# Kernel tuning notes

Hardware: AMD Instinct MI355X
Metric: run time of the kernel (lower is better)

The kernel has to match this reference:

```python
"""Hybrid conditioned decoder block: parallel S5 state-space heads + multi-head latent attention heads
(Hymba-style head groups sharing one input projection and one output projection), followed by a
squared-ReLU MLP; adaLN shift/scale/gate conditioning from a per-sequence vector c on every sub-layer.

Inputs:
  x          (BATCH, SEQ, D_MODEL) float32   residual stream
  c          (BATCH, D_MODEL)      float32   per-sequence conditioning vector
  positions  (BATCH, SEQ)          int32     absolute positions for rotary keys/queries
  per-layer parameters stacked on a leading DEPTH axis, plus final-norm parameters.
Output:
  (BATCH, SEQ, D_MODEL) float32
"""
import math
import jax, jax.numpy as jnp
from jax import lax

D_MODEL = 1024
BATCH = 16
SEQ = 4096
DEPTH = 1

D_MIX = D_MODEL
D_SSM = D_MIX // 2
SSM_GROUP = 16
N_SSM_GROUPS = D_SSM // SSM_GROUP
SSM_STATE = 64
D_ATTN = D_MIX - D_SSM
N_HEADS = 8
QK_NOPE = 64
QK_ROPE = 32
V_HEAD = D_ATTN // N_HEADS
Q_LORA = 384
KV_LORA = 256
IN_COLS = D_SSM + Q_LORA + KV_LORA + QK_ROPE
D_FF = 4 * D_MODEL
ROPE_BASE = 10000.0
Q_BLOCK = 128
EPS = 1e-6
DT_MIN = 1e-3
DT_MAX = 1e-1
N_MOD = 6


def rmsnorm(x, g):
    xf = x.astype(jnp.float32)
    y = xf * lax.rsqrt(jnp.mean(xf * xf, axis=-1, keepdims=True) + EPS)
    return (y * g.astype(jnp.float32)).astype(x.dtype)


def rope_tables(positions):
    inv_freq = ROPE_BASE ** (-jnp.arange(0, QK_ROPE, 2, dtype=jnp.float32) / QK_ROPE)
    ang = positions.astype(jnp.float32)[..., None] * inv_freq
    return jnp.cos(ang), jnp.sin(ang)


def apply_rope(x, cos, sin):
    xf = x.astype(jnp.float32)
    x1, x2 = jnp.split(xf, 2, axis=-1)
    out = jnp.concatenate([x1 * cos - x2 * sin, x1 * sin + x2 * cos], axis=-1)
    return out.astype(x.dtype)


def s5_mixer(u, lam_re, lam_im, b_re, b_im, c_re, c_im, d, log_dt, w_glu):
    """u: (B, S, D_SSM) -> (B, S, D_SSM). Groups of 16 channels drive one 64-dim complex diagonal state."""
    f32 = jnp.float32
    bsz, seq, _ = u.shape
    uf = u.astype(f32).reshape(bsz, seq, N_SSM_GROUPS, SSM_GROUP)
    lam = lax.complex(lam_re.astype(f32), lam_im.astype(f32))
    dt = jnp.exp(log_dt.astype(f32))[:, None]
    lam_bar = jnp.exp(lam * dt)
    b = lax.complex(b_re.astype(f32), b_im.astype(f32))
    b_bar = ((lam_bar - 1.0) / lam)[..., None] * b
    bu = jnp.einsum("bsgh,gph->bsgp", uf, b_bar)
    a = jnp.broadcast_to(lam_bar, (1, seq) + lam_bar.shape)

    def combine(left, right):
        a_l, b_l = left
        a_r, b_r = right
        return a_r * a_l, a_r * b_l + b_r

    _, states = lax.associative_scan(combine, (a, bu), axis=1)
    y = (jnp.einsum("bsgp,ghp->bsgh", jnp.real(states), c_re.astype(f32))
         - jnp.einsum("bsgp,ghp->bsgh", jnp.imag(states), c_im.astype(f32))
         + d.astype(f32) * uf)
    y = jax.nn.gelu(y).reshape(bsz, seq, D_SSM).astype(u.dtype)
    z = y @ w_glu
    return z[..., :D_SSM] * jax.nn.sigmoid(z[..., D_SSM:])


def causal_block_attention(q_nope, q_rope, k_nope, k_rope, v):
    """q_nope (B,S,H,dn), q_rope (B,S,H,dr), k_nope (B,S,H,dn), k_rope (B,S,dr) shared, v (B,S,H,dv)."""
    bsz, seq = q_nope.shape[:2]
    n_blocks = seq // Q_BLOCK
    scale = (QK_NOPE + QK_ROPE) ** -0.5
    key_pos = jnp.arange(seq)

    def one_block(i):
        start = i * Q_BLOCK
        qn = lax.dynamic_slice_in_dim(q_nope, start, Q_BLOCK, axis=1)
        qr = lax.dynamic_slice_in_dim(q_rope, start, Q_BLOCK, axis=1)
        s = (jnp.einsum("bqhd,bkhd->bhqk", qn, k_nope)
             + jnp.einsum("bqhr,bkr->bhqk", qr, k_rope)).astype(jnp.float32) * scale
        q_pos = start + jnp.arange(Q_BLOCK)
        mask = key_pos[None, :] <= q_pos[:, None]
        s = jnp.where(mask, s, -jnp.inf)
        p = jax.nn.softmax(s, axis=-1).astype(v.dtype)
        return jnp.einsum("bhqk,bkhd->bqhd", p, v)

    out = lax.map(one_block, jnp.arange(n_blocks))
    return out.transpose(1, 0, 2, 3, 4).reshape(bsz, seq, N_HEADS, V_HEAD)


def mla_mixer(q_lat, kv_lat, k_rope, cos, sin, q_norm_g, w_uq, kv_norm_g, w_ukv):
    """Latent attention: q_lat (B,S,Q_LORA), kv_lat (B,S,KV_LORA), k_rope (B,S,QK_ROPE) -> (B,S,D_ATTN)."""
    bsz, seq, _ = q_lat.shape
    q = (rmsnorm(q_lat, q_norm_g) @ w_uq).reshape(bsz, seq, N_HEADS, QK_NOPE + QK_ROPE)
    kv = (rmsnorm(kv_lat, kv_norm_g) @ w_ukv).reshape(bsz, seq, N_HEADS, QK_NOPE + V_HEAD)
    q_nope, q_rope = q[..., :QK_NOPE], q[..., QK_NOPE:]
    k_nope, v = kv[..., :QK_NOPE], kv[..., QK_NOPE:]
    q_rope = apply_rope(q_rope, cos[:, :, None, :], sin[:, :, None, :])
    k_rope = apply_rope(k_rope, cos, sin)
    out = causal_block_attention(q_nope, q_rope, k_nope, k_rope, v)
    return out.reshape(bsz, seq, D_ATTN)


def setup_inputs(seed: int = 0) -> dict:
    key = jax.random.key(seed)
    ks = jax.random.split(key, 32)
    f32 = jnp.float32
    L = DEPTH

    def nrm(k, shape, scale):
        return jax.random.normal(k, shape, f32) * scale

    def gain(k, shape):
        return 1.0 + 0.02 * jax.random.normal(k, shape, f32)

    x = jax.random.normal(ks[0], (BATCH, SEQ, D_MODEL), f32)
    c = jax.random.normal(ks[1], (BATCH, D_MODEL), f32)
    offset = jax.random.randint(ks[2], (BATCH, 1), 0, 2048, dtype=jnp.int32)
    positions = offset + jnp.arange(SEQ, dtype=jnp.int32)[None, :]

    n_idx = jnp.arange(SSM_STATE, dtype=f32)
    lam_re = -0.5 * jnp.exp(0.01 * jax.random.normal(ks[3], (L, N_SSM_GROUPS, SSM_STATE), f32))
    lam_im = math.pi * n_idx + 0.01 * jax.random.normal(ks[4], (L, N_SSM_GROUPS, SSM_STATE), f32)
    log_dt = jax.random.uniform(ks[5], (L, N_SSM_GROUPS), f32, math.log(DT_MIN), math.log(DT_MAX))

    return {
        "x": x,
        "c": c,
        "positions": positions,
        "ada_w": nrm(ks[6], (L, D_MODEL, N_MOD * D_MODEL), 0.5 * D_MODEL ** -0.5),
        "ada_b": nrm(ks[7], (L, N_MOD * D_MODEL), 0.02),
        "norm1_g": gain(ks[8], (L, D_MODEL)),
        "w_in": nrm(ks[9], (L, D_MODEL, IN_COLS), D_MODEL ** -0.5),
        "ssm_lambda_re": lam_re,
        "ssm_lambda_im": lam_im,
        "ssm_b_re": nrm(ks[10], (L, N_SSM_GROUPS, SSM_STATE, SSM_GROUP), (2 * SSM_GROUP) ** -0.5),
        "ssm_b_im": nrm(ks[11], (L, N_SSM_GROUPS, SSM_STATE, SSM_GROUP), (2 * SSM_GROUP) ** -0.5),
        "ssm_c_re": nrm(ks[12], (L, N_SSM_GROUPS, SSM_GROUP, SSM_STATE), (2 * SSM_STATE) ** -0.5),
        "ssm_c_im": nrm(ks[13], (L, N_SSM_GROUPS, SSM_GROUP, SSM_STATE), (2 * SSM_STATE) ** -0.5),
        "ssm_d": nrm(ks[14], (L, N_SSM_GROUPS, SSM_GROUP), 1.0),
        "ssm_log_dt": log_dt,
        "w_glu": nrm(ks[15], (L, D_SSM, 2 * D_SSM), D_SSM ** -0.5),
        "q_norm_g": gain(ks[16], (L, Q_LORA)),
        "w_uq": nrm(ks[17], (L, Q_LORA, N_HEADS * (QK_NOPE + QK_ROPE)), Q_LORA ** -0.5),
        "kv_norm_g": gain(ks[18], (L, KV_LORA)),
        "w_ukv": nrm(ks[19], (L, KV_LORA, N_HEADS * (QK_NOPE + V_HEAD)), KV_LORA ** -0.5),
        "ssm_out_g": gain(ks[20], (L, D_SSM)),
        "attn_out_g": gain(ks[21], (L, D_ATTN)),
        "w_out": nrm(ks[22], (L, D_MIX, D_MODEL), D_MIX ** -0.5),
        "norm2_g": gain(ks[23], (L, D_MODEL)),
        "w_ff1": nrm(ks[24], (L, D_MODEL, D_FF), D_MODEL ** -0.5),
        "w_ff2": nrm(ks[25], (L, D_FF, D_MODEL), D_FF ** -0.5),
        "final_ada_w": nrm(ks[26], (D_MODEL, 2 * D_MODEL), 0.5 * D_MODEL ** -0.5),
        "final_ada_b": nrm(ks[27], (2 * D_MODEL,), 0.02),
        "final_norm_g": gain(ks[28], (D_MODEL,)),
    }


def reference(x, c, positions, ada_w, ada_b, norm1_g, w_in, ssm_lambda_re, ssm_lambda_im,
              ssm_b_re, ssm_b_im, ssm_c_re, ssm_c_im, ssm_d, ssm_log_dt, w_glu,
              q_norm_g, w_uq, kv_norm_g, w_ukv, ssm_out_g, attn_out_g, w_out,
              norm2_g, w_ff1, w_ff2, final_ada_w, final_ada_b, final_norm_g):
    cond = jax.nn.silu(c)
    cos, sin = rope_tables(positions)
    s1 = D_SSM
    s2 = s1 + Q_LORA
    s3 = s2 + KV_LORA
    for l in range(DEPTH):
        mod = (cond @ ada_w[l] + ada_b[l])[:, None, :]
        shift1, scale1, gate1, shift2, scale2, gate2 = jnp.split(mod, N_MOD, axis=-1)

        h = rmsnorm(x, norm1_g[l]) * (1.0 + scale1) + shift1
        proj = h @ w_in[l]
        u = proj[..., :s1]
        q_lat = proj[..., s1:s2]
        kv_lat = proj[..., s2:s3]
        k_rope = proj[..., s3:]
        y_ssm = s5_mixer(u, ssm_lambda_re[l], ssm_lambda_im[l], ssm_b_re[l], ssm_b_im[l],
                         ssm_c_re[l], ssm_c_im[l], ssm_d[l], ssm_log_dt[l], w_glu[l])
        y_attn = mla_mixer(q_lat, kv_lat, k_rope, cos, sin, q_norm_g[l], w_uq[l],
                           kv_norm_g[l], w_ukv[l])
        y = jnp.concatenate([rmsnorm(y_ssm, ssm_out_g[l]), rmsnorm(y_attn, attn_out_g[l])], axis=-1)
        x = x + gate1 * (y @ w_out[l])

        h = rmsnorm(x, norm2_g[l]) * (1.0 + scale2) + shift2
        ff = jnp.square(jax.nn.relu(h @ w_ff1[l])) @ w_ff2[l]
        x = x + gate2 * ff

    fmod = (cond @ final_ada_w + final_ada_b)[:, None, :]
    fshift, fscale = jnp.split(fmod, 2, axis=-1)
    return rmsnorm(x, final_norm_g) * (1.0 + fscale) + fshift
```

## Files before the change

kernel.hip:

```cpp
#include <hip/hip_runtime.h>
#include <hip/hip_cooperative_groups.h>
#include <stdint.h>
#include <cstdio>
namespace cg = cooperative_groups;

#ifndef ONE_LAUNCH
#define ONE_LAUNCH 1
#endif

typedef unsigned short bf16;
typedef __attribute__((ext_vector_type(8))) short bf16x8;
typedef __attribute__((ext_vector_type(4))) float f32x4;
typedef __attribute__((ext_vector_type(16))) float f32x16;

#define NT 512
#define HSMEM (73728 + 1024)
#define SMEM_BYTES (2 * HSMEM)
#define LAS __attribute__((address_space(3)))
#define EPSN 1e-6f
#define QSCALE (0.10206207261596577f * 1.4426950408889634f)

struct P {
  const float *x, *c; const int* pos;
  const float *ada_w, *ada_b, *norm1_g, *w_in, *lam_re, *lam_im, *b_re, *b_im, *c_re, *c_im, *ssm_d, *log_dt,
// ... 193 lines not shown
#pragma unroll
            for (int r = 0; r < 4; ++r) {
              int row = row0 + r, b = row >> 12, s = row & 4095;
              float sc = rs[rl0 + r] * QSCALE;
              float x1 = acc[mt][nt][r] * sc, x2 = acc[mt][nt < 3 ? nt + 1 : nt][r] * sc;
              float2 cs = p.cs[(size_t)row * 16 + lr];
              bf16* qp = p.Q + ((size_t)((b * 8 + hq) * 4096 + s)) * 96;
              qp[64 + lr] = f2bf(x1 * cs.x - x2 * cs.y);
              qp[80 + lr] = f2bf(x1 * cs.y + x2 * cs.x);
            }
          }
        }
      } else if (EPI == EPI_KV) {
        const int hk = cb >> 7, d0 = cb & 127;
        const int b = row0 >> 12, s0 = row0 & 4095;
        if (d0 < 64) {
#pragma unroll
          for (int r = 0; r < 4; ++r)
            p.Kc[((size_t)((b * 8 + hk) * 4096 + s0 + r)) * 96 + d0 + lr] = f2bf(acc[mt][nt][r] * rs[rl0 + r]);
        } else {
          uint2 v;
          v.x = pack2(acc[mt][nt][0] * rs[rl0 + 0], acc[mt][nt][1] * rs[rl0 + 1]);
          v.y = pack2(acc[mt][nt][2] * rs[rl0 + 2], acc[mt][nt][3] * rs[rl0 + 3]);
          *(uint2*)(p.Vt + ((size_t)((b * 8 + hk) * 64 + (d0 - 64) + lr)) * 4096 + s0) = v;
        }
      } else if (EPI == EPI_S) {
#pragma unroll
        for (int r = 0; r < 4; ++r) ((float*)smem)[(rl0 + r) * 129 + col] = acc[mt][nt][r];
      } else if (EPI == EPI_Y) {
        const float dd = p.ssm_d[g * 16 + lr];
        const int j = cb >> 4;
#pragma unroll
        for (int r = 0; r < 4; ++r) {
          int row = row0 + r, b = row >> 6, c = row & 63;
          float u = bf2f(p.Ag[((size_t)(g * 1024 + row)) * 1152 + col]);
          float y = gelu_tanh(acc[mt][nt][r] + dd * u);
          p.ygelu[((size_t)(b * 4096 + c * 64 + j)) * 512 + g * 16 + lr] = f2bf(y);
        }
      } else if (EPI == EPI_GLU) {
        if ((nt & 1) == 0) {
          const int oc = (cb >> 5) * 16 + lr;
#pragma unroll
          for (int r = 0; r < 4; ++r) {
            float v = acc[mt][nt][r] * sigmoidf(acc[mt][(nt & 1) == 0 ? nt + 1 : nt][r]);
            p.ycat[(size_t)(row0 + r) * 1024 + oc] = f2bf(v);
          }
        }
      } else if (EPI == EPI_OUT) {
#pragma unroll
        for (int r = 0; r < 4; ++r) {
          int row = row0 + r, b = row >> 12;
          size_t o = (size_t)row * 1024 + col;
          p.out[o] = p.x[o] + p.mod[b * 8192 + 2048 + col] * acc[mt][nt][r] * rs[128 + rl0 + r];
        }
      } else if (EPI == EPI_FF1) {
#pragma unroll
        for (int r = 0; r < 4; ++r) {
          float v = fmaxf(acc[mt][nt][r], 0.f);
          p.hid[(size_t)(row0 + r) * 4096 + col] = f2bf(v * v);
        }
      } else if (EPI == EPI_FF2) {
#pragma unroll
        for (int r = 0; r < 4; ++r) {
          int row = row0 + r, b = row >> 12;
          size_t o = (size_t)row * 1024 + col;
          p.out[o] = p.out[o] + p.mod[b * 8192 + 5120 + col] * acc[mt][nt][r];
        }
      }
    }
  }
  if (PRE != 0) __syncthreads();
}

__device__ __forceinline__ int lds_byte(int r, int c) {
  int st = (r >> 4) * 2 + (c >> 5), rr = r & 15, cc = c & 31, ob = rr * 64 + cc * 2;
  return st * 1024 + (ob ^ (((ob >> 9) & 1) << 5));
}
__device__ __forceinline__ void stage_rc(int b, int& R, int& C) {
  int st = b / 1024, sb = b % 1024, swz = sb ^ (((sb >> 9) & 1) << 5);
  R = (st >> 1) * 16 + swz / 64;
  C = (st & 1) * 32 + (swz % 64) / 2;
}

template <int CTRL>
__device__ __forceinline__ float dpp_f(float v) {
  return __int_as_float(__builtin_amdgcn_update_dpp(0, __float_as_int(v), CTRL, 0xf, 0xf, false));
}
__device__ __forceinline__ float row16_sum(float v) {
  v += dpp_f<0xB1>(v);
  v += dpp_f<0x4E>(v);
  v += dpp_f<0x124>(v);
  v += dpp_f<0x128>(v);
  return v;
}
__device__ __forceinline__ float xhalf_sum(float x) {
  typedef __attribute__((ext_vector_type(2))) unsigned u2_t;
  const unsigned xi = __float_as_uint(x);
  u2_t r = __builtin_amdgcn_permlane32_swap(xi, xi, false, false);
  return __uint_as_float(r[0]) + __uint_as_float(r[1]);
}
#define RS_OFF 139264
#define STB_PITCH 272
#define STF_PITCH 260
#define KST_PITCH 136
#define VT_OFF 69632
#define VT_PITCH 264

typedef __attribute__((ext_vector_type(2))) unsigned u32x2;
typedef __attribute__((ext_vector_type(4))) unsigned u32x4;
__device__ __forceinline__ void lds_st2(LAS bf16* q, uint2 v) { u32x2 w; w[0] = v.x; w[1] = v.y; *(LAS u32x2*)q = w; }
__device__ __forceinline__ void lds_st4f(LAS float* q, float4 v) { f32x4 w; w[0] = v.x; w[1] = v.y; w[2] = v.z; w[3] = v.w; *(LAS f32x4*)q = w; }
__device__ __forceinline__ uint4 lds_ld4(LAS bf16* q) { u32x4 w = *(LAS u32x4*)q; return make_uint4(w[0], w[1], w[2], w[3]); }
__device__ __forceinline__ float4 lds_ld4f(LAS float* q) { f32x4 w = *(LAS f32x4*)q; return make_float4(w[0], w[1], w[2], w[3]); }

#define EPI_BAR asm volatile("s_waitcnt lgkmcnt(0)\n\ts_barrier" ::: "memory")
template <int EPI>
__device__ __forceinline__ void epi256(const P& p, f32x4 (&acc)[2][2][4][2], int brow, int bcol, LAS unsigned char* lds) {
  const int tid = otid(), wid = __builtin_amdgcn_readfirstlane(tid >> 6), lane = tid & 63, wr = wid >> 2,
            wc = wid & 3, fr = lane & 15, fq = lane >> 4;
  LAS bf16* stb = (LAS bf16*)lds;
  LAS float* stf = (LAS float*)lds;

  if (EPI == EPI_OUT || EPI == EPI_FF2) {
    const float* src = (EPI == EPI_OUT) ? p.x : p.out;
    const int goff = (EPI == EPI_OUT) ? 2048 : 5120;
    const int c4 = (tid & 63) * 4, col = bcol + c4, bb = brow >> 12, rw = tid >> 6;
    const float4 g4 = *(const float4*)(p.mod + bb * 8192 + goff + col);
    float4 n4 = make_float4(0.f, 0.f, 0.f, 0.f);
    if (EPI == EPI_OUT) {
      const float4 ng = *(const float4*)(p.norm2_g + col);
      const float4 sc2 = *(const float4*)(p.mod + bb * 8192 + 4096 + col);
      n4 = make_float4(ng.x * (1.f + sc2.x), ng.y * (1.f + sc2.y), ng.z * (1.f + sc2.z), ng.w * (1.f + sc2.w));
    }
#pragma unroll
    for (int ai = 0; ai < 2; ++ai) {
      float4 xp[16];
#pragma unroll
      for (int i = 0; i < 16; ++i) xp[i] = ld_nt4(src + (size_t)(brow + ai * 128 + i * 8 + rw) * 1024 + col);
#pragma unroll
      for (int m = 0; m < 4; ++m) {
        const int rl = wr * 64 + m * 16 + fr;
        float sc = 1.f;
        if (EPI == EPI_OUT) sc = rsqrtf(((LAS float*)(lds + RS_OFF))[ai * 128 + rl] * (1.f / 512.f) + EPSN);
#pragma unroll
        for (int bj = 0; bj < 2; ++bj)
#pragma unroll
          for (int n = 0; n < 2; ++n) {
            const int cl = bj * 128 + wc * 32 + n * 16 + fq * 4;
            f32x4 v = acc[ai][bj][m][n];
            lds_st4f(stf + rl * STF_PITCH + cl, make_float4(v[0] * sc, v[1] * sc, v[2] * sc, v[3] * sc));
          }
      }
      EPI_BAR;
#pragma unroll
      for (int i = 0; i < 16; ++i) {
        const int row = i * 8 + rw;
        float4 v = lds_ld4f(stf + row * STF_PITCH + c4);
        const int grow = brow + ai * 128 + row;
        const float4 x4 = xp[i];
        const float y0 = x4.x + g4.x * v.x, y1 = x4.y + g4.y * v.y, y2 = x4.z + g4.z * v.z, y3 = x4.w + g4.w * v.w;
        st_nt4(p.out + (size_t)grow * 1024 + col, make_float4(y0, y1, y2, y3));
        if (EPI == EPI_OUT) {
          *(uint2*)(p.hbuf + (size_t)grow * 1024 + col) = make_uint2(pack2(y0 * n4.x, y1 * n4.y), pack2(y2 * n4.z, y3 * n4.w));
          float ss = y0 * y0 + y1 * y1 + y2 * y2 + y3 * y3;
          ss = row16_sum(ss); ss += __shfl_xor(ss, 16); ss = xhalf_sum(ss);
          if ((tid & 63) == 0) atomicAdd(p.rss_x + grow, ss);
        }
      }
      EPI_BAR;
    }
    return;
  }

#pragma unroll
  for (int ai = 0; ai < 2; ++ai)
#pragma unroll
    for (int m = 0; m < 4; ++m) {
      const int rl = ai * 128 + wr * 64 + m * 16 + fr;
      const int row = brow + rl;
      float rsv = 1.f;
      LAS float* rsl = (LAS float*)(lds + RS_OFF);
      if (EPI == EPI_FF1) rsv = rsqrtf(rsl[rl] * (1.f / 1024.f) + EPSN);
      if (EPI == EPI_Q) rsv = rsqrtf(rsl[rl] * (1.f / 384.f) + EPSN) * QSCALE;
      if (EPI == EPI_KV) rsv = rsqrtf(rsl[rl] * (1.f / 256.f) + EPSN);
#pragma unroll
      for (int bj = 0; bj < 2; ++bj)
#pragma unroll
        for (int n = 0; n < 2; ++n) {
          const int cl = bj * 128 + wc * 32 + n * 16 + fq * 4;
          const int cb = bcol + bj * 128 + wc * 32 + n * 16;
          const f32x4 v = acc[ai][bj][m][n];
          const f32x4 vn = acc[ai][bj][m][1];
          if (EPI == EPI_FF1) {
            const float4 bi = lds_ld4f((LAS float*)(lds + RS_OFF + 1024) + cl);
            float a0 = fmaxf(v[0] * rsv + bi.x, 0.f), a1 = fmaxf(v[1] * rsv + bi.y, 0.f);
            float a2 = fmaxf(v[2] * rsv + bi.z, 0.f), a3 = fmaxf(v[3] * rsv + bi.w, 0.f);
            lds_st2(stb + rl * STB_PITCH + cl, make_uint2(pack2(a0 * a0, a1 * a1), pack2(a2 * a2, a3 * a3)));
          } else if (EPI == EPI_GLU) {
            if (n == 0) {
              const int oc = bj * 64 + wc * 16 + fq * 4;
              lds_st2(stb + rl * STB_PITCH + oc, make_uint2(pack2(v[0] * sigmoidf(vn[0]), v[1] * sigmoidf(vn[1])),
                             pack2(v[2] * sigmoidf(vn[2]), v[3] * sigmoidf(vn[3]))));
            }
          } else if (EPI == EPI_KV) {
            if (wc < 2) {
              lds_st2(stb + rl * KST_PITCH + bj * 64 + wc * 32 + n * 16 + fq * 4, make_uint2(pack2(v[0] * rsv, v[1] * rsv), pack2(v[2] * rsv, v[3] * rsv)));
            } else {
              LAS bf16* vt = (LAS bf16*)(lds + VT_OFF) + (bj * 64 + (wc - 2) * 32 + n * 16 + fq * 4) * VT_PITCH + rl;
              vt[0] = f2bf(v[0] * rsv); vt[VT_PITCH] = f2bf(v[1] * rsv);
              vt[2 * VT_PITCH] = f2bf(v[2] * rsv); vt[3 * VT_PITCH] = f2bf(v[3] * rsv);
            }
          } else if (EPI == EPI_Q) {
            const int hq = cb / 96, d0 = cb - hq * 96;
            if (d0 < 64) {
              lds_st2(stb + rl * STB_PITCH + cl, make_uint2(pack2(v[0] * rsv, v[1] * rsv), pack2(v[2] * rsv, v[3] * rsv)));
            } else if (d0 == 64) {
              if (n == 0) {
                const float4 c01 = *(const float4*)(p.cs + (size_t)row * 16 + fq * 4);
                const float4 c23 = *(const float4*)(p.cs + (size_t)row * 16 + fq * 4 + 2);
                float x10 = v[0] * rsv, x11 = v[1] * rsv, x12 = v[2] * rsv, x13 = v[3] * rsv;
                float x20 = vn[0] * rsv, x21 = vn[1] * rsv, x22 = vn[2] * rsv, x23 = vn[3] * rsv;
                lds_st2(stb + rl * STB_PITCH + cl, make_uint2(pack2(x10 * c01.x - x20 * c01.y, x11 * c01.z - x21 * c01.w),
                               pack2(x12 * c23.x - x22 * c23.y, x13 * c23.z - x23 * c23.w)));
                lds_st2(stb + rl * STB_PITCH + cl + 16, make_uint2(pack2(x10 * c01.y + x20 * c01.x, x11 * c01.w + x21 * c01.z),
                               pack2(x12 * c23.y + x22 * c23.x, x13 * c23.w + x23 * c23.z)));
              }
            }
          } else if (EPI == EPI_INPROJ) {
            if (cb < 1152) {
              lds_st2(stb + rl * STB_PITCH + cl, make_uint2(pack2(v[0], v[1]), pack2(v[2], v[3])));
            } else if (cb == 1152) {
              if (n == 0) {
                const float4 c01 = *(const float4*)(p.cs + (size_t)row * 16 + fq * 4);
                const float4 c23 = *(const float4*)(p.cs + (size_t)row * 16 + fq * 4 + 2);
                lds_st2(stb + rl * STB_PITCH + cl,
                        make_uint2(pack2(v[0] * c01.x - vn[0] * c01.y, v[1] * c01.z - vn[1] * c01.w),
                                   pack2(v[2] * c23.x - vn[2] * c23.y, v[3] * c23.z - vn[3] * c23.w)));
                lds_st2(stb + rl * STB_PITCH + cl + 16,
                        make_uint2(pack2(v[0] * c01.y + vn[0] * c01.x, v[1] * c01.w + vn[1] * c01.z),
                                   pack2(v[2] * c23.y + vn[2] * c23.x, v[3] * c23.w + vn[3] * c23.z)));
              }
            }
          }
        }
    }
  EPI_BAR;

  if (EPI == EPI_FF1) {
#pragma unroll
    for (int i = 0; i < 16; ++i) {
      const int chunk = i * 512 + tid, row = chunk >> 5, c8 = (chunk & 31) * 8;
      uint4 v = lds_ld4(stb + row * STB_PITCH + c8);
      u32x4 vv; vv[0] = v.x; vv[1] = v.y; vv[2] = v.z; vv[3] = v.w;
      __builtin_nontemporal_store(vv, (u32x4*)(p.hid + (size_t)(brow + row) * 4096 + bcol + c8));
    }
  } else if (EPI == EPI_GLU) {
#pragma unroll
    for (int i = 0; i < 8; ++i) {
      const int chunk = i * 512 + tid, row = chunk >> 4, c8 = (chunk & 15) * 8;
      uint4 v = lds_ld4(stb + row * STB_PITCH + c8);
      *(uint4*)(p.ycat + (size_t)(brow + row) * 1024 + (bcol >> 1) + c8) = v;
      float ss = sq2(v.x) + sq2(v.y) + sq2(v.z) + sq2(v.w);
      ss = row16_sum(ss);
      if ((tid & 15) == 0) atomicAdd(p.rss_s + brow + row, ss);
    }
  } else if (EPI == EPI_KV) {
    const int b = brow >> 12, s0 = brow & 4095, h0 = bcol >> 7;
#pragma unroll
    for (int i = 0; i < 8; ++i) {
      const int chunk = i * 512 + tid, row = chunk >> 4, c8 = (chunk & 15) * 8;
      uint4 v = lds_ld4(stb + row * KST_PITCH + c8);
      *(uint4*)(p.Kc + ((size_t)((b * 8 + h0 + (c8 >> 6)) * 4096 + s0 + row)) * 96 + (c8 & 63)) = v;
    }
#pragma unroll
    for (int i = 0; i < 8; ++i) {
      const int chunk = i * 512 + tid, vrow = chunk >> 5, s8 = (chunk & 31) * 8;
      uint4 v = lds_ld4((LAS bf16*)(lds + VT_OFF) + vrow * VT_PITCH + s8);
      *(uint4*)(p.Vt + ((size_t)((b * 8 + h0 + (vrow >> 6)) * 64 + (vrow & 63))) * 4096 + s0 + s8) = v;
    }
  } else if (EPI == EPI_Q) {
    const int b = brow >> 12, s0 = brow & 4095;
#pragma unroll
    for (int i = 0; i < 16; ++i) {
      const int chunk = i * 512 + tid, row = chunk >> 5, c8 = (chunk & 31) * 8;
      uint4 v = lds_ld4(stb + row * STB_PITCH + c8);
      const int cg = bcol + c8, hq = cg / 96, d = cg - hq * 96;
      *(uint4*)(p.Q + ((size_t)((b * 8 + hq) * 4096 + s0 + row)) * 96 + d) = v;
    }
  } else if (EPI == EPI_INPROJ) {
    if (bcol < 512) {
      const int b = brow >> 12, c0 = (brow & 4095) >> 6, g0 = bcol >> 4;
#pragma unroll
      for (int i = 0; i < 16; ++i) {
        const int q = i * 512 + tid, hh = q & 1, j = (q >> 1) & 63, cl = (q >> 7) & 3, gl = q >> 9;
        uint4 v = lds_ld4(stb + (cl * 64 + j) * STB_PITCH + gl * 16 + hh * 8);
        *(uint4*)(p.Ag + ((size_t)((g0 + gl) * 1024 + b * 64 + c0 + cl)) * 1152 + j * 16 + hh * 8) = v;
      }
    } else {
#pragma unroll
      for (int i = 0; i < 16; ++i) {
        const int chunk = i * 512 + tid, row = chunk >> 5, c8 = (chunk & 31) * 8;
        const int cg = bcol + c8;
        float ss = 0.f;
        if (cg >= 1152 && cg < 1184) {
          uint4 v = lds_ld4(stb + row * STB_PITCH + c8);
          const int grow = brow + row, bq = grow >> 12, sq = grow & 4095;
#pragma unroll
          for (int h = 0; h < 8; ++h)
            *(uint4*)(p.Kc + ((size_t)((bq * 8 + h) * 4096 + sq)) * 96 + 64 + (cg - 1152)) = v;
        }
        if (cg < 1152) {
          uint4 v = lds_ld4(stb + row * STB_PITCH + c8);
          if (cg < 896) *(uint4*)(p.qlat + (size_t)(brow + row) * 384 + (cg - 512)) = v;
          else *(uint4*)(p.kvlat + (size_t)(brow + row) * 256 + (cg - 896)) = v;
          ss = sq2(v.x) + sq2(v.y) + sq2(v.z) + sq2(v.w);
        }
        ss = row16_sum(ss);
        if ((tid & 15) == 0 && cg < 1152) atomicAdd((cg < 896 ? p.rss_q : p.rss_kv) + brow + row, ss);
      }
    }
  }
  EPI_BAR;
}

template <int EPI, int PRE>
__device__ __forceinline__ void gemm256(const P& p, const bf16* __restrict__ A, int lda, const bf16* __restrict__ Bt,
                                        int ldb, int K, int brow, int bcol, LAS unsigned char* lds) {
  const int tid = otid(), wid = __builtin_amdgcn_readfirstlane(tid >> 6), lane = tid & 63, wr = wid >> 2,
            wc = wid & 3, fr = lane & 15, fq = lane >> 4;
  const int nt = K / 64;
  if (EPI == EPI_Q || EPI == EPI_KV || EPI == EPI_FF1 || EPI == EPI_OUT) {
    const float* r0 = (EPI == EPI_Q) ? p.rss_q : (EPI == EPI_KV) ? p.rss_kv : (EPI == EPI_FF1) ? p.rss_x : p.rss_a;
    if (wid < 4) {
      __builtin_amdgcn_global_load_lds((const unsigned*)(r0 + brow + wid * 64 + lane), (LAS unsigned*)(lds + RS_OFF + wid * 256), 4, 0, 0);
    } else if (EPI == EPI_OUT) {
      __builtin_amdgcn_global_load_lds((const unsigned*)(p.rss_s + brow + (wid - 4) * 64 + lane), (LAS unsigned*)(lds + RS_OFF + 1024 + (wid - 4) * 256), 4, 0, 0);
    } else if (EPI == EPI_FF1) {
      __builtin_amdgcn_global_load_lds((const unsigned*)(p.biasff + (brow >> 12) * 4096 + bcol + (wid - 4) * 64 + lane), (LAS unsigned*)(lds + RS_OFF + 1024 + (wid - 4) * 256), 4, 0, 0);
    }
  }
  int R0, C0, R1, C1;
  stage_rc(tid * 16, R0, C0);
  stage_rc(tid * 16 + 8192, R1, C1);
  const unsigned voA0 = (unsigned)(R0 * lda + C0) * 2u, voA1 = (unsigned)(R1 * lda + C1) * 2u;
  const unsigned voB0 = (unsigned)(R0 * ldb + C0) * 2u, voB1 = (unsigned)(R1 * ldb + C1) * 2u;
  const char* Abase = (const char*)(A + (size_t)brow * lda);
  const char* Bbase = (const char*)(Bt + (size_t)bcol * ldb);
  const size_t ahalf = (size_t)128 * lda * 2, bhalf = (size_t)128 * ldb * 2;
  const unsigned ldsw = (unsigned)wid * 1024u;
  const int aoff = lds_byte(wr * 64 + fr, fq * 8), boff = lds_byte(wc * 32 + fr, fq * 8);
#define G_SA(b, h) (((b) * 2 + (h)) * 16384)
#define G_SB(b, h) ((4 + (b) * 2 + (h)) * 16384)
#define G_STA(b, h, kt) do { const char* gb_ = Abase + (h) * ahalf + (size_t)(kt) * 128; \
    __builtin_amdgcn_global_load_lds((const unsigned*)(gb_ + voA0), (LAS unsigned*)(lds + G_SA(b, h) + ldsw), 16, 0, 0); \
    __builtin_amdgcn_global_load_lds((const unsigned*)(gb_ + voA1), (LAS unsigned*)(lds + G_SA(b, h) + ldsw + 8192), 16, 0, 0); } while (0)
#define G_STB(b, h, kt) do { const char* gb_ = Bbase + (h) * bhalf + (size_t)(kt) * 128; \
    __builtin_amdgcn_global_load_lds((const unsigned*)(gb_ + voB0), (LAS unsigned*)(lds + G_SB(b, h) + ldsw), 16, 0, 0); \
    __builtin_amdgcn_global_load_lds((const unsigned*)(gb_ + voB1), (LAS unsigned*)(lds + G_SB(b, h) + ldsw + 8192), 16, 0, 0); } while (0)
#define G_LDA(dst, b, h) do { _Pragma("unroll") for (int m = 0; m < 4; ++m) _Pragma("unroll") for (int k = 0; k < 2; ++k) \
    dst[m][k] = *(const LAS bf16x8*)(lds + G_SA(b, h) + aoff + m * 2048 + k * 1024); } while (0)
#define G_LDB(dst, b, h) do { _Pragma("unroll") for (int n = 0; n < 2; ++n) _Pragma("unroll") for (int k = 0; k < 2; ++k) \
    dst[n][k] = *(const LAS bf16x8*)(lds + G_SB(b, h) + boff + n * 2048 + k * 1024); } while (0)
#define G_MMA(ai, bj, At_, Bt_) do { __builtin_amdgcn_s_setprio(1); \
    _Pragma("unroll") for (int m = 0; m < 4; ++m) _Pragma("unroll") for (int n = 0; n < 2; ++n) _Pragma("unroll") for (int k = 0; k < 2; ++k) \
      acc[ai][bj][m][n] = __builtin_amdgcn_mfma_f32_16x16x32_bf16(Bt_[n][k], At_[m][k], acc[ai][bj][m][n], 0, 0, 0); \
    __builtin_amdgcn_s_setprio(0); } while (0)
#define G_WV(n) asm volatile("s_waitcnt vmcnt(" #n ")" ::: "memory")
#define G_WL(n) asm volatile("s_waitcnt lgkmcnt(" #n ")" ::: "memory")
#define G_BAR __builtin_amdgcn_s_barrier()
#define G_SCHED __builtin_amdgcn_sched_barrier(0)

  f32x4 acc[2][2][4][2];
#pragma unroll
  for (int a = 0; a < 2; ++a)
#pragma unroll
    for (int b = 0; b < 2; ++b)
#pragma unroll
      for (int m = 0; m < 4; ++m)
#pragma unroll
        for (int n = 0; n < 2; ++n) acc[a][b][m][n] = (f32x4){0.f, 0.f, 0.f, 0.f};
  bf16x8 At[4][2], B0[2][2], B1[2][2];

  G_STB(0, 0, 0); G_STA(0, 0, 0); G_STB(0, 1, 0); G_STA(0, 1, 0);
  if (wr == 1) G_BAR;
  G_WV(4); G_BAR;
  G_STB(1, 0, 1); G_STA(1, 0, 1); G_STB(1, 1, 1);
  G_WV(6); G_BAR;
  const int tmid = (PRE == 2) ? 8 : (nt - 2);
  for (int t = 0; t < tmid; t += 2) {
    G_LDB(B0, 0, 0); G_SCHED; G_LDA(At, 0, 0); G_STA(1, 1, t + 1);
    G_WL(8); G_BAR; G_WL(0); G_MMA(0, 0, At, B0); G_BAR; G_SCHED;
    G_LDB(B1, 0, 1); G_STB(0, 0, t + 2);
    G_BAR; G_WL(0); G_MMA(0, 1, At, B1); G_BAR;
    G_LDA(At, 0, 1); G_STA(0, 0, t + 2);
    G_BAR; G_WL(0); G_MMA(1, 0, At, B0); G_BAR; G_SCHED;
    G_STB(0, 1, t + 2);
    G_WV(6); G_BAR; G_MMA(1, 1, At, B1); G_BAR;
    G_LDB(B0, 1, 0); G_SCHED; G_LDA(At, 1, 0); G_STA(0, 1, t + 2);
    G_WL(8); G_BAR; G_WL(0); G_MMA(0, 0, At, B0); G_BAR; G_SCHED;
    G_LDB(B1, 1, 1); G_STB(1, 0, t + 3);
// ... 150 lines not shown
  const bf16* Vg = p.Vt + (size_t)bh * 64 * 4096;
  const int nkt = 2 * qt + 2, nfull = 2 * qt;

  const int kr0r = t / 12, kr0c = t - kr0r * 12;
  const int kr1r = (t + 256) / 12, kr1c = (t + 256) - kr1r * 12;
  const int kr2r = (t + 512) / 12, kr2c = (t + 512) - kr2r * 12;
  const int vrow = t >> 3, vkc = t & 7;
  const bf16* kg0 = Kg + (size_t)kr0r * 96 + kr0c * 8;
  const bf16* kg1 = Kg + (size_t)kr1r * 96 + kr1c * 8;
  const bf16* kg2 = Kg + (size_t)kr2r * 96 + kr2c * 8;
  const bf16* vg0 = Vg + (size_t)vrow * 4096 + vkc * 8;
  const bf16* vg1 = Vg + (size_t)(vrow + 32) * 4096 + vkc * 8;
  const int ks0 = kr0r * KSTR + kr0c * 8, ks1 = kr1r * KSTR + kr1c * 8, ks2 = kr2r * KSTR + kr2c * 8;
  const int vs0 = 64 * KSTR + vrow * VSTR + vkc * 8, vs1 = 64 * KSTR + (vrow + 32) * VSTR + vkc * 8;
  uint4 kra, krb, krc, vra, vrb;
#define ATT_GLOAD(kt_) do { kra = *(const uint4*)(kg0 + (size_t)(kt_) * 64 * 96); krb = *(const uint4*)(kg1 + (size_t)(kt_) * 64 * 96); \
    krc = *(const uint4*)(kg2 + (size_t)(kt_) * 64 * 96); vra = *(const uint4*)(vg0 + (kt_) * 64); vrb = *(const uint4*)(vg1 + (kt_) * 64); } while (0)
#define ATT_LSTORE(buf_) do { bf16* kb_ = Ks + (buf_) * ATT_BUF; \
    *(uint4*)(kb_ + ks0) = kra; *(uint4*)(kb_ + ks1) = krb; *(uint4*)(kb_ + ks2) = krc; \
    ((uint2*)(kb_ + vs0))[0] = make_uint2(vra.x, vra.y); ((uint2*)(kb_ + vs0))[1] = make_uint2(vra.z, vra.w); \
    ((uint2*)(kb_ + vs1))[0] = make_uint2(vrb.x, vrb.y); ((uint2*)(kb_ + vs1))[1] = make_uint2(vrb.z, vrb.w); } while (0)
  ATT_GLOAD(0);
  ATT_LSTORE(0);
  ATT_GLOAD(1);
  ATT_LSTORE(1);
  __syncthreads();

  f32x16 o0, o1, sc0, sc1, sn0, sn1;
#pragma unroll
  for (int r = 0; r < 16; ++r) { o0[r] = 0.f; o1[r] = 0.f; sn0[r] = 0.f; sn1[r] = 0.f; }
  float mrun = -INFINITY, lsum = 0.f;
  const int qpos = wq0 + qi;
  att_qk(Ks, qf, qi, half, sc0, sc1);
  int bc = 0, bn = 1, bnn = 2;
  int kt = 0;
  for (; kt < nfull - 1; ++kt) {
    ATT_GLOAD(kt + 2);
    att_qk(Ks + bn * ATT_BUF, qf, qi, half, sn0, sn1);
    att_softmax_pv(Ks + bc * ATT_BUF + 64 * KSTR, sc0, sc1, o0, o1, mrun, lsum, qi, half, false, 0, qpos);
    ATT_LSTORE(bnn);
    __syncthreads();
    sc0 = sn0; sc1 = sn1;
    { int tb = bc; bc = bn; bn = bnn; bnn = tb; }
  }
  for (; kt < nkt; ++kt) {
    const bool more2 = (kt + 2 < nkt);
    if (more2) ATT_GLOAD(kt + 2);
    const bool need_next = (kt + 1 < nkt) && ((kt + 1) * 64 <= wq0 + 31);
    if (need_next) att_qk(Ks + bn * ATT_BUF, qf, qi, half, sn0, sn1);
    if (kt * 64 <= wq0 + 31)
      att_softmax_pv(Ks + bc * ATT_BUF + 64 * KSTR, sc0, sc1, o0, o1, mrun, lsum, qi, half, (kt * 64 + 63 > wq0), kt * 64, qpos);
    if (more2) ATT_LSTORE(bnn);
    __syncthreads();
    sc0 = sn0; sc1 = sn1;
    { int tb = bc; bc = bn; bn = bnn; bnn = tb; }
  }
  const float ltot = lsum + __shfl_xor(lsum, 32);
  const float inv = 1.f / ltot;
  const int b = bh >> 3, h = bh & 7;
  bf16* op = p.ycat + ((size_t)(b * 4096 + wq0 + qi)) * 1024 + 512 + h * 64 + half * 4;
  {
    float ss = 0.f;
#pragma unroll
    for (int r = 0; r < 16; ++r) { float a0 = o0[r] * inv, a1 = o1[r] * inv; ss += a0 * a0 + a1 * a1; }
    ss += __shfl_xor(ss, 32);
    if (half == 0) atomicAdd(p.rss_a + b * 4096 + wq0 + qi, ss);
  }
#pragma unroll
  for (int rg = 0; rg < 4; ++rg) {
    uint2 v0, v1;
    v0.x = pack2(o0[rg * 4 + 0] * inv, o0[rg * 4 + 1] * inv);
    v0.y = pack2(o0[rg * 4 + 2] * inv, o0[rg * 4 + 3] * inv);
    v1.x = pack2(o1[rg * 4 + 0] * inv, o1[rg * 4 + 1] * inv);
    v1.y = pack2(o1[rg * 4 + 2] * inv, o1[rg * 4 + 3] * inv);
    *(uint2*)(op + rg * 8) = v0;
    *(uint2*)(op + 32 + rg * 8) = v1;
  }
}

#define A2_STAGE 20480
#define A2_VOFF 12288
#define A2_NST 6

__device__ __forceinline__ void a2_qk(LAS unsigned char* st, const bf16x8 (&qf)[6], int qi, int half, f32x16& s0, f32x16& s1) {
#pragma unroll
  for (int r = 0; r < 16; ++r) { s0[r] = 0.f; s1[r] = 0.f; }
  bf16x8 a0[6], a1[6];
#pragma unroll
  for (int ks = 0; ks < 6; ++ks) {
    a0[ks] = *(const LAS bf16x8*)(st + ks * 2048 + qi * 32 + half * 16);
    a1[ks] = *(const LAS bf16x8*)(st + ks * 2048 + (32 + qi) * 32 + half * 16);
  }
  __builtin_amdgcn_sched_barrier(0);
  __builtin_amdgcn_s_setprio(1);
#pragma unroll
  for (int ks = 0; ks < 6; ++ks) {
    s0 = __builtin_amdgcn_mfma_f32_32x32x16_bf16(a0[ks], qf[ks], s0, 0, 0, 0);
    s1 = __builtin_amdgcn_mfma_f32_32x32x16_bf16(a1[ks], qf[ks], s1, 0, 0, 0);
  }
  __builtin_amdgcn_s_setprio(0);
}

__device__ __forceinline__ float xhalf_max(float x) {
  typedef __attribute__((ext_vector_type(2))) unsigned u2_t;
  const unsigned xi = __float_as_uint(x);
  u2_t r = __builtin_amdgcn_permlane32_swap(xi, xi, false, false);
  return fmaxf(__uint_as_float(r[0]), __uint_as_float(r[1]));
}
__device__ __forceinline__ void a2_mask(f32x16& s0, f32x16& s1, int half, int kbase, int qpos) {
#pragma unroll
  for (int r = 0; r < 16; ++r) {
    int key = kbase + (r >> 2) * 8 + half * 4 + (r & 3);
    if (key > qpos) s0[r] = -INFINITY;
    if (key + 32 > qpos) s1[r] = -INFINITY;
  }
}
__device__ __forceinline__ float a2_lanemax(const f32x16& s0, const f32x16& s1) {
  float m = s0[0];
#pragma unroll
  for (int r = 1; r < 16; ++r) m = fmaxf(m, s0[r]);
#pragma unroll
  for (int r = 0; r < 16; ++r) m = fmaxf(m, s1[r]);
  return m;
}
__device__ __forceinline__ void a2_update(float mt_, float& mrun, float& lsum, f32x16& o0, f32x16& o1) {
  mt_ = xhalf_max(mt_);
  if (__builtin_amdgcn_ballot_w64(mt_ > mrun + 8.f) != 0) {
    const float mnew = fmaxf(mrun, mt_);
    const float alpha = __builtin_amdgcn_exp2f(mrun - mnew);
    mrun = mnew;
    lsum *= alpha;
#pragma unroll
    for (int r = 0; r < 16; ++r) { o0[r] *= alpha; o1[r] *= alpha; }
  }
}
__device__ __forceinline__ float a2_exp(f32x16& s0, f32x16& s1, float mrun) {
  float ps = 0.f;
#pragma unroll
  for (int r = 0; r < 16; ++r) { s0[r] = __builtin_amdgcn_exp2f(s0[r] - mrun); ps += s0[r]; }
#pragma unroll
  for (int r = 0; r < 16; ++r) { s1[r] = __builtin_amdgcn_exp2f(s1[r] - mrun); ps += s1[r]; }
  return ps;
}
struct A2V { u32x2 vl0[4], vh0[4], vl1[4], vh1[4]; };
__device__ __forceinline__ void a2_vload(LAS unsigned char* vst, int qi, int half, A2V& f) {
  const int sw = (qi >> 1) & 7;
  LAS unsigned char* v0row = vst + qi * 128 + half * 8;
  LAS unsigned char* v1row = vst + (32 + qi) * 128 + half * 8;
#pragma unroll
  for (int kk = 0; kk < 4; ++kk) {
    const int olo = ((kk * 2) ^ sw) * 16, ohi = ((kk * 2 + 1) ^ sw) * 16;
    f.vl0[kk] = *(const LAS u32x2*)(v0row + olo); f.vh0[kk] = *(const LAS u32x2*)(v0row + ohi);
    f.vl1[kk] = *(const LAS u32x2*)(v1row + olo); f.vh1[kk] = *(const LAS u32x2*)(v1row + ohi);
  }
}
__device__ __forceinline__ void a2_pv(const A2V& f, const f32x16& s0, const f32x16& s1, f32x16& o0, f32x16& o1) {
  __builtin_amdgcn_s_setprio(1);
#pragma unroll
  for (int kk = 0; kk < 4; ++kk) {
    unsigned pk[4];
#pragma unroll
    for (int j = 0; j < 4; ++j) {
      float a = (kk < 2) ? s0[(kk & 1) * 8 + 2 * j] : s1[(kk & 1) * 8 + 2 * j];
      float b = (kk < 2) ? s0[(kk & 1) * 8 + 2 * j + 1] : s1[(kk & 1) * 8 + 2 * j + 1];
      pk[j] = pack2(a, b);
    }
    bf16x8 pb = __builtin_bit_cast(bf16x8, make_uint4(pk[0], pk[1], pk[2], pk[3]));
    bf16x8 av0 = __builtin_bit_cast(bf16x8, make_uint4(f.vl0[kk][0], f.vl0[kk][1], f.vh0[kk][0], f.vh0[kk][1]));
    bf16x8 av1 = __builtin_bit_cast(bf16x8, make_uint4(f.vl1[kk][0], f.vl1[kk][1], f.vh1[kk][0], f.vh1[kk][1]));
    o0 = __builtin_amdgcn_mfma_f32_32x32x16_bf16(av0, pb, o0, 0, 0, 0);
    o1 = __builtin_amdgcn_mfma_f32_32x32x16_bf16(av1, pb, o1, 0, 0, 0);
  }
  __builtin_amdgcn_s_setprio(0);
}
__device__ __forceinline__ void a2_softmax_pv(LAS unsigned char* vst, f32x16& s0, f32x16& s1, f32x16& o0, f32x16& o1,
                                              float& mrun, float& lsum, int qi, int half, bool domask, int kbase,
                                              int qpos) {
  A2V f;
  a2_vload(vst, qi, half, f);
  __builtin_amdgcn_sched_barrier(0);
  if (domask) a2_mask(s0, s1, half, kbase, qpos);
  a2_update(a2_lanemax(s0, s1), mrun, lsum, o0, o1);
  lsum += a2_exp(s0, s1, mrun);
  a2_pv(f, s0, s1, o0, o1);
}
__device__ __forceinline__ void a2_softmax_pv2(LAS unsigned char* vstA, LAS unsigned char* vstB, f32x16& a0, f32x16& a1,
                                               f32x16& b0, f32x16& b1, f32x16& o0, f32x16& o1, float& mrun,
                                               float& lsum, int qi, int half) {
  A2V f;
  a2_vload(vstA, qi, half, f);
  __builtin_amdgcn_sched_barrier(0);
  a2_update(fmaxf(a2_lanemax(a0, a1), a2_lanemax(b0, b1)), mrun, lsum, o0, o1);
  lsum += a2_exp(a0, a1, mrun);
  a2_pv(f, a0, a1, o0, o1);
  a2_vload(vstB, qi, half, f);
  lsum += a2_exp(b0, b1, mrun);
  a2_pv(f, b0, b1, o0, o1);
}

__device__ __forceinline__ void attn256_item(const P& p, int bh, int qt, LAS unsigned char* lds, bool do_atomic = true) {
  const int t = otid(), w = __builtin_amdgcn_readfirstlane(t >> 6), l = t & 63, qi = l & 31, half = l >> 5;
  const int q0 = qt * 256, wq0 = q0 + w * 32;
  const bf16* Qp = p.Q + ((size_t)bh * 4096 + wq0 + qi) * 96;
  bf16x8 qf[6];
  const char* Kg = (const char*)(p.Kc + (size_t)bh * 4096 * 96);
  const char* Vg = (const char*)(p.Vt + (size_t)bh * 64 * 4096);
  const int nkt = 4 * qt + 4, nfull = 4 * qt;

  const int p2 = 512 + (t & 255);
  const unsigned ko1 = (unsigned)((((t >> 1) & 63) * 96 + ((t >> 7) * 2 + (t & 1)) * 8) * 2);
  const unsigned ko2 = (unsigned)((((p2 >> 1) & 63) * 96 + ((p2 >> 7) * 2 + (p2 & 1)) * 8) * 2);
  const int vdv = t >> 3;
  const unsigned vo = (unsigned)((vdv * 4096 + (((t & 7) ^ ((vdv >> 1) & 7)) * 8)) * 2);
  const unsigned ldsw = (unsigned)w * 1024u;
#define A2_ISSUE(kt_, st_) do { \
    const char* kb_ = Kg + (size_t)(kt_) * (64 * 96 * 2); const char* vb_ = Vg + (size_t)(kt_) * 128; \
    LAS unsigned char* sb_ = lds + (st_) * A2_STAGE; \
    __builtin_amdgcn_global_load_lds((const unsigned*)(kb_ + ko1), (LAS unsigned*)(sb_ + ldsw), 16, 0, 0); \
    if (w < 4) __builtin_amdgcn_global_load_lds((const unsigned*)(kb_ + ko2), (LAS unsigned*)(sb_ + 8192 + ldsw), 16, 0, 0); \
    __builtin_amdgcn_global_load_lds((const unsigned*)(vb_ + vo), (LAS unsigned*)(sb_ + A2_VOFF + ldsw), 16, 0, 0); } while (0)
#define A2_WAIT3 do { if (w < 4) asm volatile("s_waitcnt vmcnt(9)" ::: "memory"); else asm volatile("s_waitcnt vmcnt(6)" ::: "memory"); } while (0)
#define A2_WAIT0 asm volatile("s_waitcnt vmcnt(0)" ::: "memory")
#define A2_BAR asm volatile("s_waitcnt lgkmcnt(0)\n\ts_barrier" ::: "memory")

  A2_ISSUE(0, 0); A2_ISSUE(1, 1); A2_ISSUE(2, 2); A2_ISSUE(3, 3);
#pragma unroll
  for (int ks = 0; ks < 6; ++ks) qf[ks] = *(const bf16x8*)(Qp + ks * 16 + half * 8);
  A2_WAIT0;
#pragma unroll
  for (int ks = 0; ks < 6; ++ks) asm volatile("" : "+v"(qf[ks]));
  A2_BAR;

  f32x16 o0, o1, sa0, sa1, sb0, sb1;
#pragma unroll
  for (int r = 0; r < 16; ++r) { o0[r] = 0.f; o1[r] = 0.f; }
  float mrun = -INFINITY, lsum = 0.f;
  const int qpos = wq0 + qi;
  int sA = 0;
  int kt = 0;
#define A2_WAIT2 do { if (w < 4) asm volatile("s_waitcnt vmcnt(6)" ::: "memory"); else asm volatile("s_waitcnt vmcnt(4)" ::: "memory"); } while (0)
  for (; kt + 1 < nfull; kt += 2) {
    const int sI = (sA + 4 >= A2_NST) ? sA + 4 - A2_NST : sA + 4;
    A2_ISSUE(kt + 4, sI);
    A2_ISSUE(kt + 5, sI + 1);
    a2_qk(lds + sA * A2_STAGE, qf, qi, half, sa0, sa1);
    a2_qk(lds + (sA + 1) * A2_STAGE, qf, qi, half, sb0, sb1);
    a2_softmax_pv2(lds + sA * A2_STAGE + A2_VOFF, lds + (sA + 1) * A2_STAGE + A2_VOFF, sa0, sa1, sb0, sb1, o0, o1,
                   mrun, lsum, qi, half);
    A2_WAIT2;
    A2_BAR;
    sA = (sA + 2 >= A2_NST) ? 0 : sA + 2;
  }
  for (; kt < nkt; kt += 2) {
#pragma unroll
    for (int u = 0; u < 2; ++u) {
      const int k1 = kt + u;
      if (k1 * 64 <= wq0 + 31) {
        a2_qk(lds + (sA + u) * A2_STAGE, qf, qi, half, sa0, sa1);
        a2_softmax_pv(lds + (sA + u) * A2_STAGE + A2_VOFF, sa0, sa1, o0, o1, mrun, lsum, qi, half, (k1 * 64 + 63 > wq0),
                      k1 * 64, qpos);
      }
    }
    A2_WAIT0;
    A2_BAR;
    sA = (sA + 2 >= A2_NST) ? 0 : sA + 2;
  }
  const float ltot = lsum + __shfl_xor(lsum, 32);
  const float inv = 1.f / ltot;
  const int b = bh >> 3, h = bh & 7;
  bf16* op = p.ycat + ((size_t)(b * 4096 + wq0 + qi)) * 1024 + 512 + h * 64 + half * 4;
  {
    float ss = 0.f;
#pragma unroll
    for (int r = 0; r < 16; ++r) { float a0 = o0[r] * inv, a1 = o1[r] * inv; ss += a0 * a0 + a1 * a1; }
    ss += __shfl_xor(ss, 32);
    if (half == 0 && do_atomic) atomicAdd(p.rss_a + b * 4096 + wq0 + qi, ss);
  }
#pragma unroll
  for (int rg = 0; rg < 4; ++rg) {
    uint2 v0, v1;
    v0.x = pack2(o0[rg * 4 + 0] * inv, o0[rg * 4 + 1] * inv);
    v0.y = pack2(o0[rg * 4 + 2] * inv, o0[rg * 4 + 3] * inv);
    v1.x = pack2(o1[rg * 4 + 0] * inv, o1[rg * 4 + 1] * inv);
    v1.y = pack2(o1[rg * 4 + 2] * inv, o1[rg * 4 + 3] * inv);
    *(uint2*)(op + rg * 8) = v0;
    *(uint2*)(op + 32 + rg * 8) = v1;
  }
}

template <bool TOBF>
__device__ __forceinline__ void norm_rows(const P& p, const float* __restrict__ src, const float* __restrict__ g,
                                          int shift_off, int scale_off, bf16* dstb, float* dstf, int item) {
  const int t = otid() & 255, w = t >> 6, l = t & 63;
  const int row0 = item * 16 + w;
  float4 v[4][4];
  float ss[4] = {0.f, 0.f, 0.f, 0.f};
#pragma unroll
  for (int q = 0; q < 4; ++q) {
    const float4* sp = (const float4*)(src + (size_t)(row0 + 4 * q) * 1024);
#pragma unroll
    for (int i = 0; i < 4; ++i) v[q][i] = ld_nt4((const float*)(sp + i * 64 + l));
  }
#pragma unroll
  for (int q = 0; q < 4; ++q)
#pragma unroll
    for (int i = 0; i < 4; ++i)
      ss[q] += v[q][i].x * v[q][i].x + v[q][i].y * v[q][i].y + v[q][i].z * v[q][i].z + v[q][i].w * v[q][i].w;
#pragma unroll
  for (int o = 32; o >= 1; o >>= 1) {
#pragma unroll
    for (int q = 0; q < 4; ++q) ss[q] += __shfl_xor(ss[q], o);
  }
  const float* md = p.mod + (row0 >> 12) * 8192;
#pragma unroll
  for (int i = 0; i < 4; ++i) {
    const int col = i * 256 + l * 4;
    float4 gg = *(const float4*)(g + col);
    float4 sc = *(const float4*)(md + scale_off + col);
    float4 sh = *(const float4*)(md + shift_off + col);
    const float m0 = gg.x * (1.f + sc.x), m1 = gg.y * (1.f + sc.y), m2 = gg.z * (1.f + sc.z), m3 = gg.w * (1.f + sc.w);
#pragma unroll
    for (int q = 0; q < 4; ++q) {
      const float rstd = rsqrtf(ss[q] * (1.f / 1024.f) + EPSN);
      const int row = row0 + 4 * q;
      float y0 = v[q][i].x * rstd * m0 + sh.x;
      float y1 = v[q][i].y * rstd * m1 + sh.y;
      float y2 = v[q][i].z * rstd * m2 + sh.z;
      float y3 = v[q][i].w * rstd * m3 + sh.w;
      if (TOBF) {
        uint2 o; o.x = pack2(y0, y1); o.y = pack2(y2, y3);
        *(uint2*)(dstb + (size_t)row * 1024 + col) = o;
      } else {
        st_nt4(dstf + (size_t)row * 1024 + col, make_float4(y0, y1, y2, y3));
      }
    }
  }
}

__device__ __forceinline__ void mod_item(const P& p, int item, char* smem, const int mode = 0) {
  float* cnd = (float*)smem;
  float* red = (float*)(smem + 8192);
  const int t = otid() & 255;
  const int cbk = (mode == 0) ? (item & 31) : (item & 15), ksp = (mode == 0) ? (item >> 5) : (item >> 4);
// ... 468 lines not shown
```

Measured before the change: 2.777 ms.

## Use lazy softmax rescaling with running offset folded into QK accumulator init

```diff
diff --git a/kernel.hip b/kernel.hip
--- a/kernel.hip
+++ b/kernel.hip
@@ -299,23 +299,6 @@
   C = (st & 1) * 32 + (swz % 64) / 2;
 }
 
-template <int CTRL>
-__device__ __forceinline__ float dpp_f(float v) {
-  return __int_as_float(__builtin_amdgcn_update_dpp(0, __float_as_int(v), CTRL, 0xf, 0xf, false));
-}
-__device__ __forceinline__ float row16_sum(float v) {
-  v += dpp_f<0xB1>(v);
-  v += dpp_f<0x4E>(v);
-  v += dpp_f<0x124>(v);
-  v += dpp_f<0x128>(v);
-  return v;
-}
-__device__ __forceinline__ float xhalf_sum(float x) {
-  typedef __attribute__((ext_vector_type(2))) unsigned u2_t;
-  const unsigned xi = __float_as_uint(x);
-  u2_t r = __builtin_amdgcn_permlane32_swap(xi, xi, false, false);
-  return __uint_as_float(r[0]) + __uint_as_float(r[1]);
-}
 #define RS_OFF 139264
 #define STB_PITCH 272
 #define STF_PITCH 260
@@ -380,7 +363,8 @@
         if (EPI == EPI_OUT) {
           *(uint2*)(p.hbuf + (size_t)grow * 1024 + col) = make_uint2(pack2(y0 * n4.x, y1 * n4.y), pack2(y2 * n4.z, y3 * n4.w));
           float ss = y0 * y0 + y1 * y1 + y2 * y2 + y3 * y3;
-          ss = row16_sum(ss); ss += __shfl_xor(ss, 16); ss = xhalf_sum(ss);
+#pragma unroll
+          for (int o = 32; o >= 1; o >>= 1) ss += __shfl_xor(ss, o);
           if ((tid & 63) == 0) atomicAdd(p.rss_x + grow, ss);
         }
       }
@@ -478,7 +462,8 @@
       uint4 v = lds_ld4(stb + row * STB_PITCH + c8);
       *(uint4*)(p.ycat + (size_t)(brow + row) * 1024 + (bcol >> 1) + c8) = v;
       float ss = sq2(v.x) + sq2(v.y) + sq2(v.z) + sq2(v.w);
-      ss = row16_sum(ss);
+#pragma unroll
+      for (int o = 8; o >= 1; o >>= 1) ss += __shfl_xor(ss, o);
       if ((tid & 15) == 0) atomicAdd(p.rss_s + brow + row, ss);
     }
   } else if (EPI == EPI_KV) {
@@ -532,7 +517,8 @@
           else *(uint4*)(p.kvlat + (size_t)(brow + row) * 256 + (cg - 896)) = v;
           ss = sq2(v.x) + sq2(v.y) + sq2(v.z) + sq2(v.w);
         }
-        ss = row16_sum(ss);
+#pragma unroll
+        for (int o = 8; o >= 1; o >>= 1) ss += __shfl_xor(ss, o);
         if ((tid & 15) == 0 && cg < 1152) atomicAdd((cg < 896 ? p.rss_q : p.rss_kv) + brow + row, ss);
       }
     }
@@ -849,9 +835,10 @@
 #define A2_VOFF 12288
 #define A2_NST 6
 
-__device__ __forceinline__ void a2_qk(LAS unsigned char* st, const bf16x8 (&qf)[6], int qi, int half, f32x16& s0, f32x16& s1) {
-#pragma unroll
-  for (int r = 0; r < 16; ++r) { s0[r] = 0.f; s1[r] = 0.f; }
+__device__ __forceinline__ void a2_qk(LAS unsigned char* st, const bf16x8 (&qf)[6], int qi, int half, f32x16& s0, f32x16& s1,
+                                      float init = 0.f) {
+#pragma unroll
+  for (int r = 0; r < 16; ++r) { s0[r] = init; s1[r] = init; }
   bf16x8 a0[6], a1[6];
 #pragma unroll
   for (int ks = 0; ks < 6; ++ks) {
@@ -901,6 +888,31 @@
     for (int r = 0; r < 16; ++r) { o0[r] *= alpha; o1[r] *= alpha; }
   }
 }
+__device__ __forceinline__ bool a2_update_off(float mt_, bool first, float& moff, float& lsum, f32x16& o0, f32x16& o1,
+                                              float& delta) {
+  mt_ = xhalf_max(mt_);
+  delta = 0.f;
+  if (first || __builtin_amdgcn_ballot_w64(mt_ > 8.f) != 0) {
+    delta = first ? mt_ : fmaxf(mt_, 0.f);
+    if (!first) {
+      const float alpha = __builtin_amdgcn_exp2f(-delta);
+      lsum *= alpha;
+#pragma unroll
+      for (int r = 0; r < 16; ++r) { o0[r] *= alpha; o1[r] *= alpha; }
+    }
+    moff += delta;
+    return true;
+  }
+  return false;
+}
+__device__ __forceinline__ float a2_exp0(f32x16& s0, f32x16& s1) {
+  float ps = 0.f;
+#pragma unroll
+  for (int r = 0; r < 16; ++r) { s0[r] = __builtin_amdgcn_exp2f(s0[r]); ps += s0[r]; }
+#pragma unroll
+  for (int r = 0; r < 16; ++r) { s1[r] = __builtin_amdgcn_exp2f(s1[r]); ps += s1[r]; }
+  return ps;
+}
 __device__ __forceinline__ float a2_exp(f32x16& s0, f32x16& s1, float mrun) {
   float ps = 0.f;
 #pragma unroll
@@ -941,27 +953,35 @@
   __builtin_amdgcn_s_setprio(0);
 }
 __device__ __forceinline__ void a2_softmax_pv(LAS unsigned char* vst, f32x16& s0, f32x16& s1, f32x16& o0, f32x16& o1,
-                                              float& mrun, float& lsum, int qi, int half, bool domask, int kbase,
-                                              int qpos) {
+                                              float& moff, float& lsum, int qi, int half, bool domask, int kbase,
+                                              int qpos, bool first) {
   A2V f;
   a2_vload(vst, qi, half, f);
   __builtin_amdgcn_sched_barrier(0);
   if (domask) a2_mask(s0, s1, half, kbase, qpos);
-  a2_update(a2_lanemax(s0, s1), mrun, lsum, o0, o1);
-  lsum += a2_exp(s0, s1, mrun);
+  float delta;
+  if (a2_update_off(a2_lanemax(s0, s1), first, moff, lsum, o0, o1, delta)) {
+#pragma unroll
+    for (int r = 0; r < 16; ++r) { s0[r] -= delta; s1[r] -= delta; }
+  }
+  lsum += a2_exp0(s0, s1);
   a2_pv(f, s0, s1, o0, o1);
 }
 __device__ __forceinline__ void a2_softmax_pv2(LAS unsigned char* vstA, LAS unsigned char* vstB, f32x16& a0, f32x16& a1,
-                                               f32x16& b0, f32x16& b1, f32x16& o0, f32x16& o1, float& mrun,
-                                               float& lsum, int qi, int half) {
+                                               f32x16& b0, f32x16& b1, f32x16& o0, f32x16& o1, float& moff,
+                                               float& lsum, int qi, int half, bool first) {
   A2V f;
   a2_vload(vstA, qi, half, f);
   __builtin_amdgcn_sched_barrier(0);
-  a2_update(fmaxf(a2_lanemax(a0, a1), a2_lanemax(b0, b1)), mrun, lsum, o0, o1);
-  lsum += a2_exp(a0, a1, mrun);
+  float delta;
+  if (a2_update_off(fmaxf(a2_lanemax(a0, a1), a2_lanemax(b0, b1)), first, moff, lsum, o0, o1, delta)) {
+#pragma unroll
+    for (int r = 0; r < 16; ++r) { a0[r] -= delta; a1[r] -= delta; b0[r] -= delta; b1[r] -= delta; }
+  }
+  lsum += a2_exp0(a0, a1);
   a2_pv(f, a0, a1, o0, o1);
   a2_vload(vstB, qi, half, f);
-  lsum += a2_exp(b0, b1, mrun);
+  lsum += a2_exp0(b0, b1);
   a2_pv(f, b0, b1, o0, o1);
 }
 
@@ -1001,7 +1021,7 @@
   f32x16 o0, o1, sa0, sa1, sb0, sb1;
 #pragma unroll
   for (int r = 0; r < 16; ++r) { o0[r] = 0.f; o1[r] = 0.f; }
-  float mrun = -INFINITY, lsum = 0.f;
+  float mrun = 0.f, lsum = 0.f;
   const int qpos = wq0 + qi;
   int sA = 0;
   int kt = 0;
@@ -1010,10 +1030,10 @@
     const int sI = (sA + 4 >= A2_NST) ? sA + 4 - A2_NST : sA + 4;
     A2_ISSUE(kt + 4, sI);
     A2_ISSUE(kt + 5, sI + 1);
-    a2_qk(lds + sA * A2_STAGE, qf, qi, half, sa0, sa1);
-    a2_qk(lds + (sA + 1) * A2_STAGE, qf, qi, half, sb0, sb1);
+    a2_qk(lds + sA * A2_STAGE, qf, qi, half, sa0, sa1, -mrun);
+    a2_qk(lds + (sA + 1) * A2_STAGE, qf, qi, half, sb0, sb1, -mrun);
     a2_softmax_pv2(lds + sA * A2_STAGE + A2_VOFF, lds + (sA + 1) * A2_STAGE + A2_VOFF, sa0, sa1, sb0, sb1, o0, o1,
-                   mrun, lsum, qi, half);
+                   mrun, lsum, qi, half, kt == 0);
     A2_WAIT2;
     A2_BAR;
     sA = (sA + 2 >= A2_NST) ? 0 : sA + 2;
@@ -1023,9 +1043,9 @@
     for (int u = 0; u < 2; ++u) {
       const int k1 = kt + u;
       if (k1 * 64 <= wq0 + 31) {
-        a2_qk(lds + (sA + u) * A2_STAGE, qf, qi, half, sa0, sa1);
+        a2_qk(lds + (sA + u) * A2_STAGE, qf, qi, half, sa0, sa1, -mrun);
         a2_softmax_pv(lds + (sA + u) * A2_STAGE + A2_VOFF, sa0, sa1, o0, o1, mrun, lsum, qi, half, (k1 * 64 + 63 > wq0),
-                      k1 * 64, qpos);
+                      k1 * 64, qpos, k1 == 0);
       }
     }
     A2_WAIT0;
```

Result: no change. 2.734 ms (-1.5%).
